# Kernel optimization log

Hardware: AMD Instinct MI355X
Metric: run time of the kernel (lower is better)

Reference implementation:

```python
"""Hybrid interleaved decoder trunk: DEPTH layers with alternating token mixers.

Layer i (i even): forgetting attention (FoX). Layer i (i odd): dilated sliding-window
attention with three (window, dilation) head groups merged by softmax denominators.
Every layer is a Conformer-style macaron: half-step SwiGLU -> token mixer -> half-step
SwiGLU. Each sub-layer has pre-RMSNorm plus adaLN shift/scale/gate from the conditioning c.

Inputs:  x (BATCH, SEQ, D_MODEL) f32, c (BATCH, D_MODEL) f32, positions (BATCH, SEQ) int32,
         plus per-layer parameters.
Output:  (BATCH, SEQ, D_MODEL).
"""
import jax, jax.numpy as jnp
from jax import lax

D_MODEL = 1024
BATCH = 8
SEQ = 4096
DEPTH = 4

N_MIXERS = 2
HEAD_DIM = 64
FOX_HEADS = D_MODEL // HEAD_DIM
DIL_HEADS = D_MODEL // HEAD_DIM
DIL_CONFIGS = ((128, 1), (512, 4), (2048, 16))
N_DIL_GROUPS = len(DIL_CONFIGS)
ROPE_THETA = 500000.0
ROPE_DIM = HEAD_DIM // 4
D_FF = 2816
Q_BLOCK = 128
EPS = 1e-6
MACARON_WEIGHT = 0.5
N_SUBLAYERS = 3
N_FOX_LAYERS = (DEPTH + 1) // 2
N_DIL_LAYERS = DEPTH // 2
FOX_IN = 3 * FOX_HEADS * HEAD_DIM + FOX_HEADS
DIL_IN = N_DIL_GROUPS * 3 * DIL_HEADS * HEAD_DIM


def rms_norm(x, g):
    xf = x.astype(jnp.float32)
    y = xf * lax.rsqrt(jnp.mean(xf * xf, axis=-1, keepdims=True) + EPS)
    return (y * g.astype(jnp.float32)).astype(x.dtype)


def modulate(h, shift, scale):
    return h * (1.0 + scale[:, None, :]) + shift[:, None, :]


def swiglu(h, w_gate, w_up, w_down):
    return (jax.nn.silu(h @ w_gate) * (h @ w_up)) @ w_down


def rope_tables(positions):
    half = ROPE_DIM // 2
    inv_freq = ROPE_THETA ** (-(jnp.arange(half, dtype=jnp.float32) * 2.0 / ROPE_DIM))
    ang = positions.astype(jnp.float32)[..., None] * inv_freq
    return jnp.cos(ang)[:, :, None, :], jnp.sin(ang)[:, :, None, :]


def apply_rope(x, cos, sin):
    half = ROPE_DIM // 2
    xr = x[..., :ROPE_DIM].astype(jnp.float32)
    x1, x2 = xr[..., :half], xr[..., half:]
    rot = jnp.concatenate([x1 * cos - x2 * sin, x2 * cos + x1 * sin], axis=-1).astype(x.dtype)
    return jnp.concatenate([rot, x[..., ROPE_DIM:]], axis=-1)


def fox_attention(h, w_in, b_f, q_gain, k_gain, w_out):
    """Forgetting attention: causal softmax with logit[t,s] += sum_{s<j<=t} log f_j, QK-norm, no rotary."""
    B, S, _ = h.shape
    H, hd = FOX_HEADS, HEAD_DIM
    proj = h @ w_in
    qkv = proj[..., : 3 * H * hd].reshape(B, S, 3, H, hd)
    f_logit = proj[..., 3 * H * hd:].astype(jnp.float32) + b_f.astype(jnp.float32)
    q = rms_norm(qkv[:, :, 0], q_gain).transpose(0, 2, 1, 3)
    k = rms_norm(qkv[:, :, 1], k_gain).transpose(0, 2, 1, 3)
    v = qkv[:, :, 2].transpose(0, 2, 1, 3)
    cum = jnp.cumsum(jax.nn.log_sigmoid(f_logit), axis=1).transpose(0, 2, 1)
    scale = hd ** -0.5
    outs = []
    for blk in range(S // Q_BLOCK):
        q0 = blk * Q_BLOCK
        kv_len = q0 + Q_BLOCK
        logits = jnp.einsum("bhqd,bhkd->bhqk", q[:, :, q0:kv_len], k[:, :, :kv_len]).astype(jnp.float32) * scale
        logits = logits + cum[:, :, q0:kv_len, None] - cum[:, :, None, :kv_len]
        q_idx = q0 + jnp.arange(Q_BLOCK)
        k_idx = jnp.arange(kv_len)
        mask = k_idx[None, :] <= q_idx[:, None]
        logits = jnp.where(mask[None, None], logits, -jnp.inf)
        p = jax.nn.softmax(logits, axis=-1).astype(v.dtype)
        outs.append(jnp.einsum("bhqk,bhkd->bhqd", p, v[:, :, :kv_len]))
    o = jnp.concatenate(outs, axis=2).transpose(0, 2, 1, 3).reshape(B, S, H * hd)
    return o @ w_out


def dilated_group(q, k, v, window, dilation):
    """Causal dilated window: query t attends t, t-d, t-2d, ..., t-window (keys gathered by stride).
    Returns output (B,S,H,hd) and log softmax denominator (B,S,H)."""
    B, S, H, hd = q.shape
    n_keys = window // dilation + 1
    offsets = dilation * jnp.arange(n_keys)
    scale = hd ** -0.5

    def block_fn(q0):
        qb = lax.dynamic_slice_in_dim(q, q0, Q_BLOCK, axis=1)
        t = q0 + jnp.arange(Q_BLOCK)
        idx = t[:, None] - offsets[None, :]
        valid = idx >= 0
        idx_c = jnp.maximum(idx, 0)
        kb = jnp.take(k, idx_c, axis=1)
        vb = jnp.take(v, idx_c, axis=1)
        logits = jnp.einsum("bqhd,bqkhd->bhqk", qb, kb).astype(jnp.float32) * scale
        logits = jnp.where(valid[None, None], logits, -jnp.inf)
        lse = jax.nn.logsumexp(logits, axis=-1)
        p = jnp.exp(logits - lse[..., None]).astype(v.dtype)
        ob = jnp.einsum("bhqk,bqkhd->bqhd", p, vb)
        return ob, lse

    starts = jnp.arange(S // Q_BLOCK) * Q_BLOCK
    o, lse = lax.map(block_fn, starts)
    o = o.transpose(1, 0, 2, 3, 4).reshape(B, S, H, hd)
    lse = lse.transpose(1, 0, 3, 2).reshape(B, S, H)
    return o, lse


def dilated_attention(h, cos, sin, w_in, q_gain, k_gain, w_out):
    """LongNet-style mixture of dilations; groups merged per head slot by softmax denominators."""
    B, S, _ = h.shape
    H, hd = DIL_HEADS, HEAD_DIM
    proj = (h @ w_in).reshape(B, S, N_DIL_GROUPS, 3, H, hd)
    outs, lses = [], []
    for g, (window, dilation) in enumerate(DIL_CONFIGS):
        q = apply_rope(rms_norm(proj[:, :, g, 0], q_gain[g]), cos, sin)
        k = apply_rope(rms_norm(proj[:, :, g, 1], k_gain[g]), cos, sin)
        o, lse = dilated_group(q, k, proj[:, :, g, 2], window, dilation)
        outs.append(o)
        lses.append(lse)
    alpha = jax.nn.softmax(jnp.stack(lses, axis=0), axis=0)
    o = jnp.sum(alpha[..., None] * jnp.stack(outs, axis=0).astype(jnp.float32), axis=0).astype(h.dtype)
    return o.reshape(B, S, H * hd) @ w_out


def setup_inputs(seed: int = 0) -> dict:
    key = jax.random.key(seed)
    ks = jax.random.split(key, 20)
    D = D_MODEL
    nrm = jax.random.normal
    x = nrm(ks[0], (BATCH, SEQ, D), jnp.float32)
    c = nrm(ks[1], (BATCH, D), jnp.float32)
    offs = jax.random.randint(ks[2], (BATCH, 1), 0, 4096, dtype=jnp.int32)
    positions = (offs + jnp.arange(SEQ, dtype=jnp.int32)[None, :]).astype(jnp.int32)
    mod_w = nrm(ks[3], (DEPTH, D, N_SUBLAYERS * 3 * D), jnp.float32) * (0.5 * D ** -0.5)
    mod_b = nrm(ks[4], (DEPTH, N_SUBLAYERS * 3 * D), jnp.float32) * 0.01
    norm_g = 1.0 + 0.02 * nrm(ks[5], (DEPTH, N_SUBLAYERS, D), jnp.float32)
    ffn_w_gate = nrm(ks[6], (DEPTH, 2, D, D_FF), jnp.float32) * D ** -0.5
    ffn_w_up = nrm(ks[7], (DEPTH, 2, D, D_FF), jnp.float32) * D ** -0.5
    ffn_w_down = nrm(ks[8], (DEPTH, 2, D_FF, D), jnp.float32) * D_FF ** -0.5
    fox_w_in = nrm(ks[9], (N_FOX_LAYERS, D, FOX_IN), jnp.float32) * D ** -0.5
    fox_b_f = jax.random.uniform(ks[10], (N_FOX_LAYERS, FOX_HEADS), jnp.float32, 1.0, 6.0)
    fox_q_g = 1.0 + 0.02 * nrm(ks[11], (N_FOX_LAYERS, HEAD_DIM), jnp.float32)
    fox_k_g = 1.0 + 0.02 * nrm(ks[12], (N_FOX_LAYERS, HEAD_DIM), jnp.float32)
    fox_w_out = nrm(ks[13], (N_FOX_LAYERS, FOX_HEADS * HEAD_DIM, D), jnp.float32) * (FOX_HEADS * HEAD_DIM) ** -0.5
    dil_w_in = nrm(ks[14], (N_DIL_LAYERS, D, DIL_IN), jnp.float32) * D ** -0.5
    dil_q_g = 1.0 + 0.02 * nrm(ks[15], (N_DIL_LAYERS, N_DIL_GROUPS, HEAD_DIM), jnp.float32)
    dil_k_g = 1.0 + 0.02 * nrm(ks[16], (N_DIL_LAYERS, N_DIL_GROUPS, HEAD_DIM), jnp.float32)
    dil_w_out = nrm(ks[17], (N_DIL_LAYERS, DIL_HEADS * HEAD_DIM, D), jnp.float32) * (DIL_HEADS * HEAD_DIM) ** -0.5
    return {"x": x, "c": c, "positions": positions, "mod_w": mod_w, "mod_b": mod_b,
            "norm_g": norm_g, "ffn_w_gate": ffn_w_gate, "ffn_w_up": ffn_w_up,
            "ffn_w_down": ffn_w_down, "fox_w_in": fox_w_in, "fox_b_f": fox_b_f,
            "fox_q_g": fox_q_g, "fox_k_g": fox_k_g, "fox_w_out": fox_w_out,
            "dil_w_in": dil_w_in, "dil_q_g": dil_q_g, "dil_k_g": dil_k_g, "dil_w_out": dil_w_out}


def reference(x, c, positions, mod_w, mod_b, norm_g, ffn_w_gate, ffn_w_up, ffn_w_down,
              fox_w_in, fox_b_f, fox_q_g, fox_k_g, fox_w_out,
              dil_w_in, dil_q_g, dil_k_g, dil_w_out):
    B = x.shape[0]
    D = x.shape[-1]
    cos, sin = rope_tables(positions)
    c_act = jax.nn.silu(c)
    for i in range(DEPTH):
        mod = (c_act @ mod_w[i] + mod_b[i]).reshape(B, N_SUBLAYERS, 3, D)
        shift, scale, gate = mod[:, :, 0], mod[:, :, 1], mod[:, :, 2]
        h = modulate(rms_norm(x, norm_g[i, 0]), shift[:, 0], scale[:, 0])
        x = x + MACARON_WEIGHT * gate[:, 0, None, :] * swiglu(h, ffn_w_gate[i, 0], ffn_w_up[i, 0], ffn_w_down[i, 0])
        h = modulate(rms_norm(x, norm_g[i, 1]), shift[:, 1], scale[:, 1])
        j = i // N_MIXERS
        if i % N_MIXERS == 0:
            y = fox_attention(h, fox_w_in[j], fox_b_f[j], fox_q_g[j], fox_k_g[j], fox_w_out[j])
        else:
            y = dilated_attention(h, cos, sin, dil_w_in[j], dil_q_g[j], dil_k_g[j], dil_w_out[j])
        x = x + gate[:, 1, None, :] * y
        h = modulate(rms_norm(x, norm_g[i, 2]), shift[:, 2], scale[:, 2])
        x = x + MACARON_WEIGHT * gate[:, 2, None, :] * swiglu(h, ffn_w_gate[i, 1], ffn_w_up[i, 1], ffn_w_down[i, 1])
    return x
```

## Files before the change

kernel.hip:

```cpp
#include <hip/hip_runtime.h>
#include <hip/hip_cooperative_groups.h>
#include <cstdio>
#include <cstdint>
#include <cmath>
namespace cg = cooperative_groups;
namespace pg8 {
#define PG8_LAS __attribute__((address_space(3)))
typedef unsigned short bf16_t;
typedef short bf16x8 __attribute__((ext_vector_type(8)));
typedef float f32x4 __attribute__((ext_vector_type(4)));
typedef unsigned u32x4 __attribute__((ext_vector_type(4)));
constexpr int BM = 256, BK = 64, HALF = 128, HTB = HALF * BK * 2  , STAGE_BYTES = 8 * HTB, NXCD = 8, WGM = 8;

__host__ __device__ __forceinline__ int lds_byte(int r, int c) { const int st = (r >> 4) * 2 + (c >> 5), rr = r & 15, cc = c & 31, ob = rr * 64 + cc * 2; return st * 1024 + (ob ^ (((ob >> 9) & 1) << 5)); }
__host__ __device__ __forceinline__ void stage_rc(int b, int& R, int& C) { const int st = b / 1024, sb = b % 1024, swz = sb ^ (((sb >> 9) & 1) << 5); R = (st >> 1) * 16 + swz / 64; C = (st & 1) * 32 + (swz % 64) / 2; }
__host__ __device__ __forceinline__ int perm32(int rho) { const int n = rho >> 4, i = rho & 15; return 8 * (i >> 2) + 4 * n + (i & 3); }

struct Unit { int pm, pn; };
struct Gemm { const bf16_t* A; const bf16_t* Bt; int M, N, K; };

struct StaticOrder {
    int nM, nN, nwg, G, c;
    __host__ __device__ void init(int M, int N, int G_, int c_) { nM = M / BM; nN = N / BM; nwg = nM * nN; G = G_; c = c_; }
    __host__ __device__ bool next(int i, Unit& u) const {
// ... 106 lines not shown
                    const float rstd = 1.0f / sqrtf(ss * (1.0f / 64.0f) + 1e-6f);
#pragma unroll
                    for (int bj = 0; bj < 2; ++bj)
#pragma unroll
                        for (int n = 0; n < 2; ++n) v[bj][n] = v[bj][n] * rstd * gv[bj][n];
                    if (!fox) {
#pragma unroll
                        for (int n = 0; n < 2; ++n) {
                            const f32x4 c = *(const f32x4*)(cs + (size_t)row * 8 + 4 * n), s = *(const f32x4*)(sn + (size_t)row * 8 + 4 * n);
                            f32x4 oth;
#pragma unroll
                            for (int e = 0; e < 4; ++e) oth[e] = __shfl_xor(v[0][n][e], 16);
                            const f32x4 r0 = v[0][n] * c - oth * s, r1 = v[0][n] * c + oth * s;
                            v[0][n] = (fq == 0) ? r0 : ((fq == 1) ? r1 : v[0][n]);
                        }
                    }
                    bf16_t* rowp = base + (size_t)row * pitch + cw;
#pragma unroll
                    for (int bj = 0; bj < 2; ++bj) {
                        const f32x4 v0 = v[bj][0], v1 = v[bj][1];
                        u32x4 w; w.x = cvt_pk_bf16(v0[0], v0[1]); w.y = cvt_pk_bf16(v0[2], v0[3]); w.z = cvt_pk_bf16(v1[0], v1[1]); w.w = cvt_pk_bf16(v1[2], v1[3]);
                        *(u32x4*)(rowp + bj * 32) = w;
                    }
                }
        }
    }
};

struct EpiAny {
    static constexpr bool PERM = true, AFTER_DRAIN = false;
    int kind; EpiSwiGLU s; EpiResid r; EpiQKV q;
    __device__ __forceinline__ void operator()(const f32x4 (&acc)[2][2][4][2], const Unit& u, int wr, int wc, int fr, int fq) const {
        if (kind == 0) s(acc, u, wr, wc, fr, fq); else if (kind == 1) r(acc, u, wr, wc, fr, fq); else q(acc, u, wr, wc, fr, fq);
    }
};
template <class Epi, class Sched, bool ALIGN_EPI = false, bool SP2 = false>
__device__ __forceinline__ void gemm_phase(PG8_LAS unsigned char* lds, const Gemm g, const Sched& S, const Epi& E) {
    int tid_ = threadIdx.x; asm volatile("" : "+v"(tid_)); const int tid = tid_, wid = __builtin_amdgcn_readfirstlane(tid >> 6), lane = tid & 63, wr = wid >> 2, wc = wid & 3, fr = lane & 15, fq = lane >> 4;
    const int K = g.K, nt = K / BK;
    unsigned voffA[2], voffB[2];
#pragma unroll
    for (int i = 0; i < 2; ++i) { int R, C; stage_rc(tid * 16 + i * 8192, R, C); const int Rb = Epi::PERM ? ((R & ~31) + perm32(R & 31)) : R;
        voffA[i] = (unsigned)(R * K + C) * 2u; voffB[i] = (unsigned)(Rb * K + C) * 2u; }
    const size_t kstep = (size_t)(BK * 2);
    const size_t hstep = (size_t)HALF * K * 2;
    const size_t tstep = 2 * hstep;
    const unsigned ldsw = (unsigned)wid * 1024u;
    const int aoff = lds_byte(wr * 64 + fr, fq * 8), boff = lds_byte(wc * 32 + fr, fq * 8);
#define PG8_SA(b, h) (((b) * 2 + (h)) * HTB)
#define PG8_SB(b, h) ((4 + (b) * 2 + (h)) * HTB)
#define PG8_STAGE(bufoff, gbase, voff) do { _Pragma("unroll") for (int _i = 0; _i < 2; ++_i) \
        __builtin_amdgcn_global_load_lds((const unsigned*)((const char*)(gbase) + (voff)[_i]), (PG8_LAS unsigned*)(lds + (bufoff) + ldsw + _i * 8192), 16, 0, 0); } while (0)
#define PG8_LDA(dst, b, h) do { _Pragma("unroll") for (int m = 0; m < 4; ++m) _Pragma("unroll") for (int k = 0; k < 2; ++k) dst[m][k] = *(const PG8_LAS bf16x8*)(lds + PG8_SA(b, h) + aoff + m * 2048 + k * 1024); } while (0)
#define PG8_LDB(dst, b, h) do { _Pragma("unroll") for (int n = 0; n < 2; ++n) _Pragma("unroll") for (int k = 0; k < 2; ++k) dst[n][k] = *(const PG8_LAS bf16x8*)(lds + PG8_SB(b, h) + boff + n * 2048 + k * 1024); } while (0)
#define PG8_MMA(ai, bj, At, Bt) do { __builtin_amdgcn_s_setprio(1); _Pragma("unroll") for (int m = 0; m < 4; ++m) _Pragma("unroll") for (int n = 0; n < 2; ++n) _Pragma("unroll") for (int k = 0; k < 2; ++k) \
        acc[ai][bj][m][n] = __builtin_amdgcn_mfma_f32_16x16x32_bf16(Bt[n][k], At[m][k], acc[ai][bj][m][n], 0, 0, 0); __builtin_amdgcn_s_setprio(0); } while (0)
#define PG8_WAIT_V(n) asm volatile("s_waitcnt vmcnt(" #n ")" ::: "memory")
#define PG8_WAIT_L(n) asm volatile("s_waitcnt lgkmcnt(" #n ")" ::: "memory")
#define PG8_BAR __builtin_amdgcn_s_barrier()
#define PG8_SCHED __builtin_amdgcn_sched_barrier(0)
    Unit cur, nxt; int ui = 0;
    if (!S.next(0, cur)) return;
    f32x4 acc[2][2][4][2];
#pragma unroll
    for (int a = 0; a < 2; ++a)
#pragma unroll
        for (int b = 0; b < 2; ++b)
#pragma unroll
            for (int m = 0; m < 4; ++m)
#pragma unroll
                for (int n = 0; n < 2; ++n) acc[a][b][m][n] = (f32x4){0.f, 0.f, 0.f, 0.f};
    bf16x8 At[4][2], B0[2][2], B1[2][2];
    const char* cA = (const char*)g.A + (size_t)cur.pm * tstep; const char* cB = (const char*)g.Bt + (size_t)cur.pn * tstep;
    S.a_ready(cur);
    if constexpr (SP2) {
        PG8_STAGE(PG8_SB(0, 0), cB, voffB); PG8_STAGE(PG8_SB(0, 1), cB + hstep, voffB); PG8_STAGE(PG8_SA(0, 0), cA, voffA); PG8_STAGE(PG8_SA(0, 1), cA + hstep, voffA);
        if (wr == 1) PG8_BAR;
        PG8_WAIT_V(2); PG8_BAR;
        PG8_STAGE(PG8_SB(1, 0), cB + kstep, voffB); PG8_STAGE(PG8_SA(1, 0), cA + kstep, voffA); PG8_STAGE(PG8_SB(1, 1), cB + hstep + kstep, voffB);
        PG8_WAIT_V(6); PG8_BAR;
    } else {
        PG8_STAGE(PG8_SB(0, 0), cB, voffB); PG8_STAGE(PG8_SA(0, 0), cA, voffA); PG8_STAGE(PG8_SB(0, 1), cB + hstep, voffB); PG8_STAGE(PG8_SA(0, 1), cA + hstep, voffA);
        if (wr == 1) PG8_BAR;
        PG8_WAIT_V(4); PG8_BAR;
        PG8_STAGE(PG8_SB(1, 0), cB + kstep, voffB); PG8_STAGE(PG8_SA(1, 0), cA + kstep, voffA); PG8_STAGE(PG8_SB(1, 1), cB + hstep + kstep, voffB);
        PG8_WAIT_V(6); PG8_BAR;
    }
    for (;;) {
        const bool has_next = S.next(ui + 1, nxt);
        const char* nA = has_next ? (const char*)g.A + (size_t)nxt.pm * tstep : cA; const char* nB = has_next ? (const char*)g.Bt + (size_t)nxt.pn * tstep : cB;
        for (int t = 0; t < nt; t += 2) {
            const bool last = (t == nt - 2);
            const char* a1 = cA + (size_t)(t + 1) * kstep;
            const char* a2 = last ? nA : cA + (size_t)(t + 2) * kstep; const char* b2 = last ? nB : cB + (size_t)(t + 2) * kstep;
            const char* a3 = a2 + kstep; const char* b3 = b2 + kstep;
            if (last && has_next) S.a_ready(nxt);
            if constexpr (SP2) {
            PG8_LDB(B0, 0, 0); PG8_LDB(B1, 0, 1); PG8_SCHED; PG8_LDA(At, 0, 0); PG8_STAGE(PG8_SA(1, 1), a1 + hstep, voffA);
            PG8_WAIT_V(8); PG8_WAIT_L(0); PG8_BAR; PG8_MMA(0, 0, At, B0); PG8_MMA(0, 1, At, B1); PG8_BAR; PG8_SCHED;
            PG8_LDA(At, 0, 1); PG8_STAGE(PG8_SB(0, 0), b2, voffB); PG8_STAGE(PG8_SB(0, 1), b2 + hstep, voffB); PG8_STAGE(PG8_SA(0, 0), a2, voffA);
            PG8_WAIT_V(8); PG8_WAIT_L(0); PG8_BAR; PG8_MMA(1, 0, At, B0); PG8_MMA(1, 1, At, B1); PG8_BAR; PG8_SCHED;
            PG8_LDB(B0, 1, 0); PG8_LDB(B1, 1, 1); PG8_SCHED; PG8_LDA(At, 1, 0); PG8_STAGE(PG8_SA(0, 1), a2 + hstep, voffA);
            PG8_WAIT_V(8); PG8_WAIT_L(0); PG8_BAR; PG8_MMA(0, 0, At, B0); PG8_MMA(0, 1, At, B1); PG8_BAR; PG8_SCHED;
            PG8_LDA(At, 1, 1); PG8_STAGE(PG8_SB(1, 0), b3, voffB); PG8_STAGE(PG8_SB(1, 1), b3 + hstep, voffB); PG8_STAGE(PG8_SA(1, 0), a3, voffA);
            PG8_WAIT_V(8); PG8_WAIT_L(0); PG8_BAR; PG8_MMA(1, 0, At, B0); PG8_MMA(1, 1, At, B1); PG8_BAR; PG8_SCHED;
            } else {
            PG8_LDB(B0, 0, 0); PG8_SCHED; PG8_LDA(At, 0, 0); PG8_STAGE(PG8_SA(1, 1), a1 + hstep, voffA);
            PG8_WAIT_L(8); PG8_BAR; PG8_WAIT_L(0); PG8_MMA(0, 0, At, B0); PG8_BAR; PG8_SCHED;
            PG8_LDB(B1, 0, 1); PG8_STAGE(PG8_SB(0, 0), b2, voffB);
            PG8_BAR; PG8_WAIT_L(0); PG8_MMA(0, 1, At, B1); PG8_BAR;
            PG8_LDA(At, 0, 1); PG8_STAGE(PG8_SA(0, 0), a2, voffA);
            PG8_BAR; PG8_WAIT_L(0); PG8_MMA(1, 0, At, B0); PG8_BAR; PG8_SCHED;
            PG8_STAGE(PG8_SB(0, 1), b2 + hstep, voffB);
            PG8_WAIT_V(6); PG8_BAR; PG8_MMA(1, 1, At, B1); PG8_BAR;
            PG8_LDB(B0, 1, 0); PG8_SCHED; PG8_LDA(At, 1, 0); PG8_STAGE(PG8_SA(0, 1), a2 + hstep, voffA);
            PG8_WAIT_L(8); PG8_BAR; PG8_WAIT_L(0); PG8_MMA(0, 0, At, B0); PG8_BAR; PG8_SCHED;
            PG8_LDB(B1, 1, 1); PG8_STAGE(PG8_SB(1, 0), b3, voffB);
            PG8_BAR; PG8_WAIT_L(0); PG8_MMA(0, 1, At, B1); PG8_BAR;
            PG8_LDA(At, 1, 1); PG8_STAGE(PG8_SA(1, 0), a3, voffA);
            PG8_BAR; PG8_WAIT_L(0); PG8_MMA(1, 0, At, B0); PG8_BAR; PG8_SCHED;
            PG8_STAGE(PG8_SB(1, 1), b3 + hstep, voffB);
            PG8_WAIT_V(6); PG8_BAR; PG8_MMA(1, 1, At, B1); PG8_BAR;
            }
        }
        if constexpr (ALIGN_EPI) { if (wr == 0) PG8_BAR; }
        if constexpr (!Epi::AFTER_DRAIN) { E(acc, cur, wr, wc, fr, fq); S.done(cur); }
        if (!has_next) break;
#pragma unroll
        for (int a = 0; a < 2; ++a)
#pragma unroll
            for (int b = 0; b < 2; ++b)
#pragma unroll
                for (int m = 0; m < 4; ++m)
#pragma unroll
                    for (int n = 0; n < 2; ++n) acc[a][b][m][n] = (f32x4){0.f, 0.f, 0.f, 0.f};
        cur = nxt; cA = nA; cB = nB; ++ui;
        if constexpr (ALIGN_EPI) { if (wr == 1) PG8_BAR; }
    }
    PG8_WAIT_V(0);
    if constexpr (!ALIGN_EPI) { if (wr == 0) PG8_BAR; }
    PG8_BAR;
    if constexpr (Epi::AFTER_DRAIN) { E.fused(acc, cur, wr, wc, fr, fq, lds, wid, lane); S.done(cur); }
#undef PG8_SA
#undef PG8_SB
#undef PG8_STAGE
#undef PG8_LDA
#undef PG8_LDB
#undef PG8_MMA
#undef PG8_WAIT_V
#undef PG8_WAIT_L
#undef PG8_BAR
#undef PG8_SCHED
}
}
namespace att {
#define LAS __attribute__((address_space(3)))
typedef unsigned short bf16_t;
typedef short bf16x8 __attribute__((ext_vector_type(8)));
typedef short s16x4 __attribute__((ext_vector_type(4)));
typedef short v4i16_t __attribute__((ext_vector_type(4)));
typedef float f32x4 __attribute__((ext_vector_type(4)));
typedef float f32x16 __attribute__((ext_vector_type(16)));
typedef unsigned u32x4 __attribute__((ext_vector_type(4)));
constexpr int KOFF = 0, VOFF = 16384, CUM_OFF = 32768, WSF_OFF = 49152, PF_OFF = 51200;
constexpr float LOG2E = 1.4426950408889634f;
__device__ __forceinline__ int crow(int r, int hi) { return (r & 3) + 8 * (r >> 2) + 4 * hi; }
__device__ __forceinline__ unsigned cvtpk(float lo, float hi) { unsigned r; asm volatile("v_cvt_pk_bf16_f32 %0, %1, %2" : "=v"(r) : "v"(lo), "v"(hi)); return r; }
__device__ __forceinline__ s16x4 vtr(const LAS unsigned char* p) { return __builtin_bit_cast(s16x4, __builtin_amdgcn_ds_read_tr16_b64_v4i16((LAS v4i16_t*)p)); }

struct Unit {
    const bf16_t* Q; const bf16_t* K; const bf16_t* V; bf16_t* O;
    long stride;
    int q0, t_lo, t_hi, window;
    int bias;
    float* lse; long lse_stride;
};

__device__ __forceinline__ void unit_run(LAS unsigned char* lds, const Unit& U) {
    int tid_ = threadIdx.x; asm volatile("" : "+v"(tid_)); const int tid = tid_, lane = tid & 63, r32 = lane & 31, hi = lane >> 5;
    const int wid = __builtin_amdgcn_readfirstlane(tid >> 6);
    const int srow = tid >> 3, sch = tid & 7;
    const bf16_t* kg = U.K + (long)srow * U.stride + sch * 8;
    const bf16_t* vg = U.V + (long)srow * U.stride + sch * 8;
    const int kst = KOFF + sch * 1024 + srow * 16;
    const int vst = VOFF + (sch >> 2) * 4096 + srow * 64 + (sch & 3) * 16;
    const int uq = U.q0 + wid * 32 + r32;
    bf16x8 qr[4];
#pragma unroll
    for (int d0 = 0; d0 < 4; ++d0) qr[d0] = *(const bf16x8*)(U.Q + (long)uq * U.stride + d0 * 16 + hi * 8);
    float m = -1e30f, l = 0.f;
    f32x16 o0, o1;
#pragma unroll
    for (int r = 0; r < 16; ++r) { o0[r] = 0.f; o1[r] = 0.f; }
    LAS float* wsf = (LAS float*)(lds + WSF_OFF) + wid * 64;
    const LAS float* cumL = (const LAS float*)(lds + CUM_OFF);
    const int wq_lo = U.q0 + wid * 32, wq_hi = wq_lo + 31;
    u32x4 kreg, vreg;
    {
        const long go = (long)U.t_lo * 64 * U.stride;
        kreg = *(const u32x4*)(kg + go); vreg = *(const u32x4*)(vg + go);
        *(LAS u32x4*)(lds + kst) = kreg; *(LAS u32x4*)(lds + vst) = vreg;
    }
    const LAS unsigned char* vp0 = lds + VOFF + ((lane >> 4) & 1) * 32 + (lane & 3) * 8 + (4 * hi + ((lane & 15) >> 2)) * 64;
    const LAS unsigned char* kp0 = lds + KOFF + hi * 1024 + r32 * 16;
    for (int t = U.t_lo; t < U.t_hi; ++t) {
        const int cur = (t - U.t_lo) & 1;
        const bool more = (t + 1 < U.t_hi);
        if (more) { const long go = (long)(t + 1) * 64 * U.stride; kreg = *(const u32x4*)(kg + go); vreg = *(const u32x4*)(vg + go); }
        __syncthreads();
        const bool need = (64 * t <= wq_hi) && (64 * t + 63 >= wq_lo - U.window);
        if (need) {
            const LAS unsigned char* kb = kp0 + cur * 8192;
            f32x16 p0, p1;
#pragma unroll
            for (int r = 0; r < 16; ++r) { p0[r] = 0.f; p1[r] = 0.f; }
#pragma unroll
            for (int d0 = 0; d0 < 4; ++d0) {
                const bf16x8 b0 = *(const LAS bf16x8*)(kb + d0 * 2048), b1 = *(const LAS bf16x8*)(kb + d0 * 2048 + 512);
                p0 = __builtin_amdgcn_mfma_f32_32x32x16_bf16(b0, qr[d0], p0, 0, 0, 0);
                p1 = __builtin_amdgcn_mfma_f32_32x32x16_bf16(b1, qr[d0], p1, 0, 0, 0);
            }
            if (U.bias) {
#pragma unroll
                for (int g = 0; g < 4; ++g) {
                    const f32x4 c0 = *(const LAS f32x4*)(cumL + 64 * t + 8 * g + 4 * hi), c1 = *(const LAS f32x4*)(cumL + 64 * t + 32 + 8 * g + 4 * hi);
#pragma unroll
                    for (int e = 0; e < 4; ++e) { p0[4 * g + e] += c0[e]; p1[4 * g + e] += c1[e]; }
                }
            }
            const bool need_mask = (64 * t + 63 > wq_lo) || (64 * t < wq_hi - U.window);
            if (need_mask) {
                const int lo_ok = uq - U.window;
#pragma unroll
                for (int r = 0; r < 16; ++r) {
                    const int kv = 64 * t + crow(r, hi);
                    if (kv > uq || kv < lo_ok) p0[r] = -INFINITY;
                    if (kv + 32 > uq || kv + 32 < lo_ok) p1[r] = -INFINITY;
                }
            }
            float mx = fmaxf(p0[0], p1[0]);
#pragma unroll
            for (int r = 1; r < 16; ++r) mx = fmaxf(mx, fmaxf(p0[r], p1[r]));
            mx = fmaxf(mx, __shfl_xor(mx, 32));
            const float mn = fmaxf(m, mx);
            const float alpha = __builtin_amdgcn_exp2f(m - mn);
            m = mn;
            float rs = 0.f;
#pragma unroll
            for (int r = 0; r < 16; ++r) { p0[r] = __builtin_amdgcn_exp2f(p0[r] - mn); p1[r] = __builtin_amdgcn_exp2f(p1[r] - mn); rs += p0[r] + p1[r]; }
            l = l * alpha + rs;
            if (hi == 0) wsf[r32] = alpha;
#pragma unroll
            for (int g = 0; g < 4; ++g) {
                const f32x4 a = *(const LAS f32x4*)(wsf + 8 * g + 4 * hi);
#pragma unroll
                for (int e = 0; e < 4; ++e) { o0[4 * g + e] *= a[e]; o1[4 * g + e] *= a[e]; }
            }
            u32x4 pw[4];
#pragma unroll
            for (int c = 0; c < 4; ++c) {
                pw[0][c] = cvtpk(p0[2 * c], p0[2 * c + 1]); pw[1][c] = cvtpk(p0[8 + 2 * c], p0[8 + 2 * c + 1]);
                pw[2][c] = cvtpk(p1[2 * c], p1[2 * c + 1]); pw[3][c] = cvtpk(p1[8 + 2 * c], p1[8 + 2 * c + 1]);
            }
            const LAS unsigned char* vp = vp0 + cur * 8192;
#pragma unroll
            for (int ks = 0; ks < 4; ++ks) {
                const s16x4 a0 = vtr(vp + ks * 1024), a1 = vtr(vp + ks * 1024 + 512), c0 = vtr(vp + 4096 + ks * 1024), c1 = vtr(vp + 4096 + ks * 1024 + 512);
                const bf16x8 pa = __builtin_bit_cast(bf16x8, pw[ks]);
                const bf16x8 v0 = (bf16x8){a0[0], a0[1], a0[2], a0[3], a1[0], a1[1], a1[2], a1[3]};
                const bf16x8 v1 = (bf16x8){c0[0], c0[1], c0[2], c0[3], c1[0], c1[1], c1[2], c1[3]};
                o0 = __builtin_amdgcn_mfma_f32_32x32x16_bf16(pa, v0, o0, 0, 0, 0);
                o1 = __builtin_amdgcn_mfma_f32_32x32x16_bf16(pa, v1, o1, 0, 0, 0);
            }
        }
        if (more) { *(LAS u32x4*)(lds + kst + (cur ^ 1) * 8192) = kreg; *(LAS u32x4*)(lds + vst + (cur ^ 1) * 8192) = vreg; }
    }
    l += __shfl_xor(l, 32);
    if (hi == 0) { wsf[32 + r32] = l; if (U.lse) U.lse[(long)uq * U.lse_stride] = m + __builtin_amdgcn_logf(l); }
    bf16_t* Ow = U.O + (long)(U.q0 + wid * 32) * U.stride;
#pragma unroll
    for (int g = 0; g < 4; ++g) {
        const f32x4 lv = *(const LAS f32x4*)(wsf + 32 + 8 * g + 4 * hi);
#pragma unroll
        for (int e = 0; e < 4; ++e) {
            const int r = 4 * g + e; const float rl = 1.0f / lv[e];
            bf16_t* op = Ow + (long)crow(r, hi) * U.stride + r32;
            const unsigned w0 = cvtpk(o0[r] * rl, 0.f), w1 = cvtpk(o1[r] * rl, 0.f);
            op[0] = (bf16_t)(w0 & 0xffffu); op[32] = (bf16_t)(w1 & 0xffffu);
        }
    }
}
#undef LAS
}
#define LAS __attribute__((address_space(3)))
typedef unsigned short bf16_t;
typedef float f32x4 __attribute__((ext_vector_type(4)));
typedef unsigned u32x4 __attribute__((ext_vector_type(4)));
typedef unsigned u32x2 __attribute__((ext_vector_type(2)));

constexpr int NB = 8, SEQ = 4096, DM = 1024, MT = NB * SEQ, FF = 2816, NH = 16, MODN = 9216;
constexpr int NTHREADS = 512, NWAVES = 8;
constexpr float LOG2E = 1.4426950408889634f;
constexpr size_t MiB = (size_t)1 << 20;
constexpr size_t WS_MOD = 1 * MiB, WS_COS = 3 * MiB, WS_SIN = 4 * MiB, WS_CUM = 5 * MiB, WS_CHT = 7 * MiB, WS_LSE = 8 * MiB;
constexpr size_t WS_W = 16 * MiB, FFN_BLK = (size_t)(2 * FF * DM + DM * FF) * 2, FFN_DOWN_OFF = (size_t)2 * FF * DM * 2;
constexpr size_t WS_FOXIN = WS_W + 8 * FFN_BLK, FOXIN_SZ = (size_t)3072 * DM * 2;
constexpr size_t WS_FOXOUT = WS_FOXIN + 2 * FOXIN_SZ, OUT_SZ = (size_t)DM * DM * 2;
constexpr size_t WS_DILIN = WS_FOXOUT + 2 * OUT_SZ, DILIN_SZ = (size_t)9216 * DM * 2;
constexpr size_t WS_DILOUT = WS_DILIN + 2 * DILIN_SZ;
constexpr size_t WS_H = WS_DILOUT + 2 * OUT_SZ;
constexpr size_t WS_BIG = WS_H + (size_t)MT * DM * 2;
constexpr size_t WS_END = WS_BIG + (size_t)(MT / 2) * 9216 * 2;
static_assert(WS_W + 8 * FFN_BLK == 148 * MiB && WS_H == 204 * MiB && WS_END == 556 * MiB, "workspace map");
constexpr int LDS_BYTES = 147456;

__device__ __forceinline__ unsigned f2bf(float f) { unsigned u = __builtin_bit_cast(unsigned, f); return (u + 0x7fffu + ((u >> 16) & 1u)) >> 16; }
__device__ __forceinline__ unsigned pk2(float lo, float hi) { return f2bf(lo) | (f2bf(hi) << 16); }
__device__ __forceinline__ float bflo(unsigned w) { return __builtin_bit_cast(float, w << 16); }
__device__ __forceinline__ float bfhi(unsigned w) { return __builtin_bit_cast(float, w & 0xffff0000u); }
__device__ __forceinline__ float wave_sum(float v) {
#pragma unroll
    for (int o = 1; o < 64; o <<= 1) v += __shfl_xor(v, o);
    return v;
}

__device__ __forceinline__ int fresh_tid() { int t = threadIdx.x; asm volatile("" : "+v"(t)); return t; }
struct Args { const void* in[18]; float* out; unsigned char* ws; int ph_lo, ph_hi; };

__device__ __forceinline__ int map_row(int kind, int n0) {
    if (kind == 0) return n0;
    if (kind == 1) return 256 * (n0 >> 7) + (n0 & 127);
    if (kind == 2) return 256 * (n0 >> 7) + 128 + (n0 & 127);
    return (n0 & ~255) + 128 * ((n0 >> 5) & 1) + 32 * ((n0 >> 6) & 3);
}
__device__ __forceinline__ void conv_item(const float* W, int K, int Npitch, int nblk, bf16_t* WT, int kind, LAS float* scr, int item, int lane) {
    const int kb = item / nblk, nb = item % nblk, k0 = 64 * kb, n0 = 32 * nb;
    const int drow0 = map_row(kind, n0);
#pragma unroll 8
    for (int i = 0; i < 32; ++i) { const int kk = 2 * i + (lane >> 5); scr[kk * 33 + (lane & 31)] = W[(size_t)(k0 + kk) * Npitch + n0 + (lane & 31)]; }
    asm volatile("s_waitcnt lgkmcnt(0)" ::: "memory");
    const int c = lane & 7;
#pragma unroll
    for (int j = 0; j < 4; ++j) { const int n = (lane >> 3) + 8 * j; const LAS float* s = scr + (8 * c) * 33 + n;
        u32x4 o; o.x = pk2(s[0 * 33], s[1 * 33]); o.y = pk2(s[2 * 33], s[3 * 33]); o.z = pk2(s[4 * 33], s[5 * 33]); o.w = pk2(s[6 * 33], s[7 * 33]);
        *(u32x4*)(WT + (size_t)(drow0 + n) * K + k0 + 8 * c) = o; }
    asm volatile("s_waitcnt lgkmcnt(0)" ::: "memory");
}

template <class AT> __device__ __forceinline__ void prologue_phase(AT& a, LAS unsigned char* lds) {
    const int tid = fresh_tid(), lane = tid & 63, wid = __builtin_amdgcn_readfirstlane(tid >> 6);
    const int G = gridDim.x, bid = blockIdx.x;
    unsigned char* ws = a.ws;
    {
        const float* c = (const float*)a.in[1]; const float* mod_w = (const float*)a.in[3]; const float* mod_b = (const float*)a.in[4];
        float* modbuf = (float*)(ws + WS_MOD);
        LAS float* cact = (LAS float*)lds;
        LAS float* red = (LAS float*)(lds + 32768);
        for (int e = tid; e < NB * DM; e += NTHREADS) { const int b = e >> 10, k = e & 1023; const float v = c[e]; cact[k * 8 + b] = v / (1.0f + __expf(-v)); }
        __syncthreads();
        for (int task = bid; task < 4 * 144; task += G) {
            const int i = task / 144, n0 = (task % 144) * 64, n = n0 + lane;
            float acc[8];
#pragma unroll
            for (int b = 0; b < 8; ++b) acc[b] = 0.f;
            const float* wp = mod_w + ((size_t)i * DM + 128 * wid) * MODN + n;
#pragma unroll 4
            for (int kk = 0; kk < 128; ++kk) {
                const float wv = wp[(size_t)kk * MODN];
                const f32x4 c0 = *(const LAS f32x4*)(cact + (128 * wid + kk) * 8), c1 = *(const LAS f32x4*)(cact + (128 * wid + kk) * 8 + 4);
                acc[0] += c0[0] * wv; acc[1] += c0[1] * wv; acc[2] += c0[2] * wv; acc[3] += c0[3] * wv;
                acc[4] += c1[0] * wv; acc[5] += c1[1] * wv; acc[6] += c1[2] * wv; acc[7] += c1[3] * wv;
            }
#pragma unroll
            for (int b = 0; b < 8; ++b) red[(wid * 8 + b) * 64 + lane] = acc[b];
            __syncthreads();
            {
                const int b = tid >> 6; float s = 0.f;
#pragma unroll
                for (int w = 0; w < 8; ++w) s += red[(w * 8 + b) * 64 + lane];
                s += mod_b[(size_t)i * MODN + n];
                const int sidx = n / 3072, j = (n >> 10) % 3;
                if (j == 1) s += 1.0f;
                if (j == 2 && sidx != 1) s *= 0.5f;
                modbuf[((size_t)i * NB + b) * MODN + n] = s;
            }
            __syncthreads();
        }
    }
    __syncthreads();
    {
        const int* pos = (const int*)a.in[2];
        float* cs = (float*)(ws + WS_COS); float* sn = (float*)(ws + WS_SIN);
        for (int e = bid * NTHREADS + tid; e < MT * 8; e += G * NTHREADS) {
            const int i = e & 7;
            const float invf = (i == 0) ? 1.0f : (i == 1) ? 0.1939227432012558f : (i == 2) ? 0.03760603070259094f : (i == 3) ? 0.007292664609849453f
                             : (i == 4) ? 0.0014142135623842478f : (i == 5) ? 0.00027424818836152554f : (i == 6) ? 5.3182957344688475e-05f : 1.0313385246263351e-05f;
            const float ang = (float)pos[e >> 3] * invf;
            const double rev = (double)ang * 0.15915494309189535;
            const float fr = (float)(rev - floor(rev));
            cs[e] = __builtin_amdgcn_cosf(fr); sn[e] = __builtin_amdgcn_sinf(fr);
        }
    }
    {
        LAS float* scr = (LAS float*)(lds + wid * 16384);
        const float* wg = (const float*)a.in[6]; const float* wu = (const float*)a.in[7]; const float* wd = (const float*)a.in[8];
        const float* fin = (const float*)a.in[9]; const float* fout = (const float*)a.in[13];
        const float* din = (const float*)a.in[14]; const float* dout = (const float*)a.in[17];
        const int gw = bid * NWAVES + wid, NGW = G * NWAVES;
        constexpr int I_FFN = 1408, I_FIN = 1536, I_OUT = 512, I_DIN = 4608;
        constexpr int NITEMS = 8 * 3 * I_FFN + 2 * I_FIN + 2 * I_OUT + 2 * I_DIN + 2 * I_OUT;
        for (int it = gw; it < NITEMS; it += NGW) {
            int r = it;
            if (r < 8 * 3 * I_FFN) {
                const int f = r / (3 * I_FFN); r -= f * 3 * I_FFN; const int w3 = r / I_FFN; r -= w3 * I_FFN;
                bf16_t* gu = (bf16_t*)(ws + WS_W + (size_t)f * FFN_BLK);
                if (w3 == 0) conv_item(wg + (size_t)f * DM * FF, DM, FF, FF / 32, gu, 1, scr, r, lane);
                else if (w3 == 1) conv_item(wu + (size_t)f * DM * FF, DM, FF, FF / 32, gu, 2, scr, r, lane);
                else conv_item(wd + (size_t)f * FF * DM, FF, DM, DM / 32, (bf16_t*)(ws + WS_W + (size_t)f * FFN_BLK + FFN_DOWN_OFF), 0, scr, r, lane);
                continue;
            }
            r -= 8 * 3 * I_FFN;
            if (r < 2 * I_FIN) { const int j = r / I_FIN; r -= j * I_FIN; conv_item(fin + (size_t)j * DM * 3088, DM, 3088, 96, (bf16_t*)(ws + WS_FOXIN + (size_t)j * FOXIN_SZ), 3, scr, r, lane); continue; }
            r -= 2 * I_FIN;
            if (r < 2 * I_OUT) { const int j = r / I_OUT; r -= j * I_OUT; conv_item(fout + (size_t)j * DM * DM, DM, DM, 32, (bf16_t*)(ws + WS_FOXOUT + (size_t)j * OUT_SZ), 0, scr, r, lane); continue; }
            r -= 2 * I_OUT;
            if (r < 2 * I_DIN) { const int j = r / I_DIN; r -= j * I_DIN; conv_item(din + (size_t)j * DM * 9216, DM, 9216, 288, (bf16_t*)(ws + WS_DILIN + (size_t)j * DILIN_SZ), 3, scr, r, lane); continue; }
            r -= 2 * I_DIN;
            { const int j = r / I_OUT; r -= j * I_OUT; conv_item(dout + (size_t)j * DM * DM, DM, DM, 32, (bf16_t*)(ws + WS_DILOUT + (size_t)j * OUT_SZ), 0, scr, r, lane); }
        }
    }
}

template <bool FOX>
__device__ __forceinline__ void norm_phase(LAS unsigned char* lds, const float* xin, const float* g, const float* sc1p, const float* shift, bf16_t* hout,
                                           const float* wf_src, const float* bfv, float* cumloc, float* chtot) {
    const int tid = fresh_tid(), lane = tid & 63, wid = __builtin_amdgcn_readfirstlane(tid >> 6);
    const int G = gridDim.x;
    LAS float* wfL = (LAS float*)lds;
    if (FOX) {
        for (int k = tid; k < DM; k += NTHREADS) {
            const float* src = wf_src + (size_t)k * 3088;
#pragma unroll
            for (int q = 0; q < 4; ++q) { const f32x4 v = *(const f32x4*)(src + 4 * q);
#pragma unroll
                for (int e = 0; e < 4; ++e) wfL[(4 * q + e) * DM + k] = v[e]; }
        }
        __syncthreads();
    }
    for (int chunk = blockIdx.x; chunk < MT / 128; chunk += G) {
        const int b = chunk >> 5;
        const int row_base = chunk * 128 + wid * 16;
        f32x4 A[4], Bc[4];
#pragma unroll
        for (int j = 0; j < 4; ++j) {
            const int col = 4 * lane + 256 * j;
            A[j] = *(const f32x4*)(g + col) * *(const f32x4*)(sc1p + (size_t)b * MODN + col);
            Bc[j] = *(const f32x4*)(shift + (size_t)b * MODN + col);
        }
        float run = 0.f;
#pragma unroll 1
        for (int rg = 0; rg < 4; ++rg) {
            f32x4 hv[4][4];
#pragma unroll
            for (int rr = 0; rr < 4; ++rr) {
                const float* xr = xin + (size_t)(row_base + rg * 4 + rr) * DM + 4 * lane;
#pragma unroll
                for (int j = 0; j < 4; ++j) hv[rr][j] = *(const f32x4*)(xr + 256 * j);
            }
#pragma unroll
            for (int rr = 0; rr < 4; ++rr) {
                float ss = 0.f;
#pragma unroll
                for (int j = 0; j < 4; ++j) { const f32x4 t = hv[rr][j] * hv[rr][j]; ss += (t[0] + t[1]) + (t[2] + t[3]); }
                ss = wave_sum(ss);
                const float rstd = 1.0f / sqrtf(ss * (1.0f / DM) + 1e-6f);
                bf16_t* orow = hout + (size_t)(row_base + rg * 4 + rr) * DM + 4 * lane;
#pragma unroll
                for (int j = 0; j < 4; ++j) {
                    hv[rr][j] = hv[rr][j] * rstd * A[j] + Bc[j];
                    u32x2 w; w.x = pk2(hv[rr][j][0], hv[rr][j][1]); w.y = pk2(hv[rr][j][2], hv[rr][j][3]);
                    *(u32x2*)(orow + 256 * j) = w;
                }
            }
            if (FOX) {
                float zs[4] = {0.f, 0.f, 0.f, 0.f};
#pragma unroll 1
                for (int hh = 0; hh < 16; ++hh) {
                    f32x4 wv[4];
#pragma unroll
                    for (int j = 0; j < 4; ++j) wv[j] = *(const LAS f32x4*)(wfL + hh * DM + 4 * lane + 256 * j);
#pragma unroll
                    for (int rr = 0; rr < 4; ++rr) {
                        float s = 0.f;
#pragma unroll
                        for (int j = 0; j < 4; ++j) { const f32x4 t = hv[rr][j] * wv[j]; s += (t[0] + t[1]) + (t[2] + t[3]); }
                        s = wave_sum(s);
                        zs[rr] = ((lane & 15) == hh) ? s : zs[rr];
                    }
                }
                const float bfl = bfv[lane & 15];
                float* cp = cumloc + ((size_t)(b * NH + (lane & 15))) * SEQ + (chunk & 31) * 128 + wid * 16 + rg * 4;
#pragma unroll
                for (int rr = 0; rr < 4; ++rr) {
                    const float z = zs[rr] + bfl;
                    const float ls = -(fmaxf(-z, 0.f) + log1pf(__expf(-fabsf(z))));
                    run += ls;
                    if (lane < 16) cp[rr] = run;
                }
            }
        }
        if (FOX) { if (lane < 16) chtot[(b * NH + lane) * 256 + (chunk & 31) * 8 + wid] = run; }
    }
}

__device__ __forceinline__ void merge_phase(const bf16_t* qkv, const float* lse, bf16_t* hout) {
    const int tid = fresh_tid(), lane = tid & 63, wid = tid >> 6;
    const int gw = blockIdx.x * NWAVES + wid, NGW = gridDim.x * NWAVES;
    const int head = lane >> 2;
    for (int row = gw; row < MT / 2; row += NGW) {
        float ls[3], w[3];
#pragma unroll
        for (int g = 0; g < 3; ++g) ls[g] = lse[((size_t)row * 3 + g) * NH + head];
        const float mx = fmaxf(ls[0], fmaxf(ls[1], ls[2]));
        float sw = 0.f;
#pragma unroll
        for (int g = 0; g < 3; ++g) { w[g] = __builtin_amdgcn_exp2f(ls[g] - mx); sw += w[g]; }
        const float inv = 1.0f / sw;
        float acc[16];
#pragma unroll
        for (int e = 0; e < 16; ++e) acc[e] = 0.f;
#pragma unroll
        for (int g = 0; g < 3; ++g) {
            const u32x4* p = (const u32x4*)(qkv + (size_t)row * 9216 + g * 3072 + 16 * lane);
            const u32x4 v0 = p[0], v1 = p[1]; const float wg = w[g] * inv;
#pragma unroll
            for (int e = 0; e < 4; ++e) { acc[2 * e] += wg * bflo(v0[e]); acc[2 * e + 1] += wg * bfhi(v0[e]); acc[8 + 2 * e] += wg * bflo(v1[e]); acc[8 + 2 * e + 1] += wg * bfhi(v1[e]); }
        }
        u32x4 o0, o1;
#pragma unroll
        for (int e = 0; e < 4; ++e) { o0[e] = pk2(acc[2 * e], acc[2 * e + 1]); o1[e] = pk2(acc[8 + 2 * e], acc[8 + 2 * e + 1]); }
        u32x4* op = (u32x4*)(hout + (size_t)row * DM + 16 * lane);
        op[0] = o0; op[1] = o1;
    }
}

__device__ __forceinline__ void fox_attn_phase(LAS unsigned char* lds, bf16_t* Qb, const bf16_t* Kb, const bf16_t* Vb, const float* cumloc, const float* chtot) {
    const int tid = fresh_tid(), lane = tid & 63;
    const int G = gridDim.x;
    LAS float* cumL = (LAS float*)(lds + att::CUM_OFF);
    LAS float* pfL = (LAS float*)(lds + att::PF_OFF);
    LAS float* wtL = (LAS float*)(lds + att::PF_OFF + 1024);
    for (int i = 0;; ++i) {
        const int id = i * G + blockIdx.x; if (id >= NB * NH * 16) break;
        const int bh = id & 127, jj = id >> 7, qb = jj ^ ((jj >> 1) & 1);
        __syncthreads();
        {
            float v = (tid < 256) ? chtot[bh * 256 + tid] : 0.f; const float own = v;
#pragma unroll
            for (int off = 1; off < 64; off <<= 1) { const float t = __shfl_up(v, off); if (lane >= off) v += t; }
            if (lane == 63 && tid < 256) wtL[tid >> 6] = v;
            __syncthreads();
            float pre = 0.f;
            for (int w = 0; w < (tid >> 6); ++w) pre += (w < 4) ? wtL[w] : 0.f;
            if (tid < 256) pfL[tid] = v - own + pre;
        }
        __syncthreads();
        const int nk = qb * 256 + 256;
        for (int s = tid; s < nk; s += NTHREADS) cumL[s] = -(cumloc[(size_t)bh * SEQ + s] + pfL[s >> 4]) * LOG2E;
        att::Unit U;
        const size_t base = (size_t)(bh >> 4) * SEQ * DM + (size_t)(bh & 15) * 64;
        U.Q = Qb + base; U.K = Kb + base; U.V = Vb + base; U.O = Qb + base; U.stride = DM;
        U.q0 = qb * 256; U.t_lo = 0; U.t_hi = 4 * qb + 4; U.window = 1 << 30; U.bias = 1; U.lse = nullptr; U.lse_stride = 0;
        att::unit_run(lds, U);
    }
}
__device__ __forceinline__ void dil_attn_phase(LAS unsigned char* lds, bf16_t* qkv, float* lse) {
    const int G = gridDim.x;
    for (int i = 0;; ++i) {
        const int id = i * G + blockIdx.x; if (id >= 4 * NH * 48) break;
        const int sub = id & 15, g = (id >> 4) % 3, h = (id / 48) & 15, bl = id / 768;
        int d, rho, blk;
        if (g == 0) { d = 1; rho = 0; blk = sub; } else if (g == 1) { d = 4; rho = sub >> 2; blk = sub & 3; } else { d = 16; rho = sub; blk = 0; }
        __syncthreads();
        att::Unit U;
        const size_t rowl = (size_t)bl * SEQ + rho;
        bf16_t* qp = qkv + rowl * 9216 + (size_t)g * 3072 + h * 64;
        U.Q = qp; U.K = qp + 1024; U.V = qp + 2048; U.O = qp; U.stride = (long)d * 9216;
        U.q0 = blk * 256; U.t_lo = (4 * blk - 2 > 0) ? 4 * blk - 2 : 0; U.t_hi = 4 * blk + 4; U.window = 128; U.bias = 0;
        U.lse = lse + (rowl * 3 + g) * NH + h; U.lse_stride = (long)d * 48;
        att::unit_run(lds, U);
    }
}

#ifndef PMASK
#define PMASK 255
#endif
enum { OP_NORM = 0, OP_GU = 1, OP_DOWN = 2, OP_QKV = 3, OP_ATT = 4, OP_OUT = 5, OP_PROJ = 6, OP_DATT = 7, OP_MERGE = 8 };
constexpr int N_PHASES = 1 + 2 * 10 + 2 * 14;

typedef const Args __attribute__((address_space(4))) CArgs;
__device__ __forceinline__ CArgs& fresh_args() { unsigned long long p = (unsigned long long)__builtin_amdgcn_kernarg_segment_ptr(); asm volatile("" : "+s"(p)); return *(CArgs*)p; }
__device__ __forceinline__ void run_phase(LAS unsigned char* lds, int ph) {
    CArgs& a = fresh_args();
    if (ph == 0) { if (PMASK & 1) prologue_phase(a, lds); return; }
    int p = ph - 1, layer = 0, n;
    for (;;) { n = (layer & 1) ? 14 : 10; if (p < n) break; p -= n; ++layer; }
    const bool dil = (layer & 1) != 0; const int j = layer >> 1;
    int op, sub, hb = 0, ffn = 0;
    if (p < 3) { sub = 0; ffn = 0; op = p; }
    else if (p >= n - 3) { sub = 2; ffn = 1; op = p - (n - 3); }
    else { sub = 1; const int q = p - 3;
        if (!dil) op = (q == 0) ? OP_NORM : (q == 1) ? OP_QKV : (q == 2) ? OP_ATT : OP_OUT;
        else if (q == 0) op = OP_NORM; else if (q == 7) op = OP_OUT; else { hb = (q - 1) / 3; const int r = (q - 1) % 3; op = (r == 0) ? OP_PROJ : (r == 1) ? OP_DATT : OP_MERGE; } }
    unsigned char* ws = a.ws;
    const float* x0 = (const float*)a.in[0];
    float* xo = a.out;
    const bool first = (layer == 0 && sub == 0);
    const float* xin = first ? x0 : (const float*)xo;
    const float* modl = (const float*)(ws + WS_MOD) + (size_t)layer * NB * MODN + (size_t)sub * 3 * DM;
    bf16_t* HB = (bf16_t*)(ws + WS_H);
    bf16_t* BIG = (bf16_t*)(ws + WS_BIG);
    const int G = gridDim.x, bid = blockIdx.x;
    const int f = layer * 2 + ffn;
    if (op == OP_NORM && (PMASK & 2)) {
        const float* g = (const float*)a.in[5] + (size_t)(layer * 3 + sub) * DM;
        if (sub == 1 && !dil)
            norm_phase<true>(lds, xin, g, modl + DM, modl, HB, (const float*)a.in[9] + (size_t)j * DM * 3088 + 3072, (const float*)a.in[10] + j * NH, (float*)(ws + WS_CUM), (float*)(ws + WS_CHT));
        else
            norm_phase<false>(lds, xin, g, modl + DM, modl, HB, nullptr, nullptr, nullptr, nullptr);
    } else if ((op == OP_GU || op == OP_DOWN || op == OP_OUT || op == OP_QKV || op == OP_PROJ) && (PMASK & 4)) {
        pg8::Gemm gm; pg8::StaticOrder S; pg8::EpiAny E;
        E.kind = 0; E.s.Hd = BIG; E.r.xin = xin; E.r.xout = xo; E.r.coef = modl + 2 * DM;
        E.q.out = BIG; E.q.fox = 1; E.q.qg = nullptr; E.q.kg = nullptr; E.q.cs = nullptr; E.q.sn = nullptr;
        if (op == OP_GU) { gm = pg8::Gemm{HB, (const bf16_t*)(ws + WS_W + (size_t)f * FFN_BLK), MT, 2 * FF, DM}; E.kind = 0; }
        else if (op == OP_DOWN) { gm = pg8::Gemm{BIG, (const bf16_t*)(ws + WS_W + (size_t)f * FFN_BLK + FFN_DOWN_OFF), MT, DM, FF}; E.kind = 1; }
        else if (op == OP_OUT) { E.kind = 1;
            if (!dil) gm = pg8::Gemm{BIG, (const bf16_t*)(ws + WS_FOXOUT + (size_t)j * OUT_SZ), MT, DM, DM};
            else gm = pg8::Gemm{HB, (const bf16_t*)(ws + WS_DILOUT + (size_t)j * OUT_SZ), MT, DM, DM}; }
        else if (op == OP_QKV) { E.kind = 2;
            gm = pg8::Gemm{HB, (const bf16_t*)(ws + WS_FOXIN + (size_t)j * FOXIN_SZ), MT, 3072, DM};
            E.q.qg = (const float*)a.in[11] + j * 64; E.q.kg = (const float*)a.in[12] + j * 64; }
        else { E.kind = 2; E.q.fox = 0;
            gm = pg8::Gemm{HB + (size_t)hb * (MT / 2) * DM, (const bf16_t*)(ws + WS_DILIN + (size_t)j * DILIN_SZ), MT / 2, 9216, DM};
            E.q.qg = (const float*)a.in[15] + j * 192; E.q.kg = (const float*)a.in[16] + j * 192;
            E.q.cs = (const float*)(ws + WS_COS) + (size_t)hb * (MT / 2) * 8; E.q.sn = (const float*)(ws + WS_SIN) + (size_t)hb * (MT / 2) * 8; }
        S.init(gm.M, gm.N, G, bid);
        pg8::gemm_phase<pg8::EpiAny, pg8::StaticOrder, true, true>(lds, gm, S, E);
    } else if (op == OP_ATT && (PMASK & 32)) {
        fox_attn_phase(lds, BIG, BIG + (size_t)MT * DM, BIG + (size_t)2 * MT * DM, (const float*)(ws + WS_CUM), (const float*)(ws + WS_CHT));
    } else if (op == OP_DATT && (PMASK & 64)) {
        dil_attn_phase(lds, BIG, (float*)(ws + WS_LSE));
    } else if (op == OP_MERGE && (PMASK & 128)) {
        merge_phase(BIG, (const float*)(ws + WS_LSE), HB + (size_t)hb * (MT / 2) * DM);
    }
}

#ifndef MK_COOP
#define MK_COOP 1
#endif

__global__ void __launch_bounds__(NTHREADS, 2) mk_fwd(Args a) {
    extern __shared__ __attribute__((aligned(16))) unsigned char lds_raw[];
    LAS unsigned char* lds = (LAS unsigned char*)lds_raw;
    const int lo = fresh_args().ph_lo;
    for (int ph = lo;; ++ph) {
        run_phase(lds, ph);
        if (ph + 1 >= fresh_args().ph_hi) break;
        cg::this_grid().sync();
    }
}

extern "C" void kernel_launch(void* const* d_in, const int* in_sizes, int n_in, void* d_out, int out_size, void* d_ws, size_t ws_size, hipStream_t stream) {
    static int grid = 0;
    if (grid == 0) {
        if (n_in != 18 || out_size != MT * DM || ws_size < WS_END) { fprintf(stderr, "kernel_launch: unexpected shapes (n_in %d, out %d, ws %zu; need ws >= %zu)\n", n_in, out_size, ws_size, (size_t)WS_END); grid = -1; return; }
        int dev = 0, cus = 0, per_cu = 0;
        if (hipGetDevice(&dev) != hipSuccess || hipDeviceGetAttribute(&cus, hipDeviceAttributeMultiprocessorCount, dev) != hipSuccess) { grid = -1; return; }
        if (hipFuncSetAttribute((const void*)mk_fwd, hipFuncAttributeMaxDynamicSharedMemorySize, LDS_BYTES) != hipSuccess) { fprintf(stderr, "kernel_launch: hipFuncSetAttribute failed\n"); grid = -1; return; }
        if (hipOccupancyMaxActiveBlocksPerMultiprocessor(&per_cu, (const void*)mk_fwd, NTHREADS, LDS_BYTES) != hipSuccess || per_cu < 1) { per_cu = 1; (void)hipGetLastError(); }
        grid = cus * per_cu;
    }
    if (grid < 0) return;
    Args a{};
    for (int i = 0; i < 18; ++i) a.in[i] = d_in[i];
    a.out = (float*)d_out; a.ws = (unsigned char*)d_ws;
#if MK_COOP
    a.ph_lo = 0; a.ph_hi = N_PHASES;
    void* args[] = {&a};
    hipError_t e = hipLaunchCooperativeKernel((const void*)mk_fwd, dim3(grid), dim3(NTHREADS), args, LDS_BYTES, stream);
    if (e != hipSuccess) fprintf(stderr, "cooperative launch failed: %s (grid %d)\n", hipGetErrorString(e), grid);
#else
    for (int ph = 0; ph < N_PHASES; ++ph) {
        a.ph_lo = ph; a.ph_hi = ph + 1;
        hipLaunchKernelGGL(mk_fwd, dim3(grid), dim3(NTHREADS), LDS_BYTES, stream, a);
    }
#endif
}
```

Baseline: 9.671 ms.

## Replace cooperative grid sync with hierarchical per-XCD atomic barrier

```diff
diff --git a/kernel.hip b/kernel.hip
--- a/kernel.hip
+++ b/kernel.hip
@@ -432,6 +432,7 @@
 constexpr int NTHREADS = 512, NWAVES = 8;
 constexpr float LOG2E = 1.4426950408889634f;
 constexpr size_t MiB = (size_t)1 << 20;
+constexpr size_t WS_BAR = 0, WS_BAR_BYTES = 16384;
 constexpr size_t WS_MOD = 1 * MiB, WS_COS = 3 * MiB, WS_SIN = 4 * MiB, WS_CUM = 5 * MiB, WS_CHT = 7 * MiB, WS_LSE = 8 * MiB;
 constexpr size_t WS_W = 16 * MiB, FFN_BLK = (size_t)(2 * FF * DM + DM * FF) * 2, FFN_DOWN_OFF = (size_t)2 * FF * DM * 2;
 constexpr size_t WS_FOXIN = WS_W + 8 * FFN_BLK, FOXIN_SZ = (size_t)3072 * DM * 2;
@@ -720,6 +721,74 @@
         U.lse = lse + (rowl * 3 + g) * NH + h; U.lse_stride = (long)d * 48;
         att::unit_run(lds, U);
     }
+}
+
+#define XB_TMO      128
+#define XB_XCNT(j)  (256  + 64 * (j))
+#define XB_XSUB(j)  (1280 + 64 * (j))
+#define XB_XGEN(j)  (2304 + 64 * (j))
+#define XB_TOP      3328
+#define XB_TOPGEN   3392
+#define XCD_BAR_WORDS 3456
+#define XB_SPIN_CAP (1u << 18)
+
+__device__ __forceinline__ unsigned xb_ld(unsigned* p)              { return __hip_atomic_load(p, __ATOMIC_RELAXED, __HIP_MEMORY_SCOPE_AGENT); }
+__device__ __forceinline__ unsigned xb_add(unsigned* p, unsigned v) { return __hip_atomic_fetch_add(p, v, __ATOMIC_RELAXED, __HIP_MEMORY_SCOPE_AGENT); }
+__device__ __forceinline__ unsigned xb_xcc_id() { return (unsigned)__builtin_amdgcn_s_getreg((3 << 11) | 20) & 0xFu; }
+#define XB_SPIN(cond, bar) do { unsigned _sp = 0; while (cond) { __builtin_amdgcn_s_sleep(1); \
+    if ((++_sp & 255u) == 0u) { if (xb_ld(&(bar)[XB_TMO])) break; if (_sp > XB_SPIN_CAP) { atomicAdd(&(bar)[XB_TMO], 1u); break; } } } } while (0)
+
+struct XcdBarrier {
+    unsigned* bar; unsigned x;
+    volatile LAS unsigned* st;
+};
+
+__device__ __forceinline__ XcdBarrier xcd_barrier_post(unsigned* bar, volatile LAS unsigned* st) {
+    XcdBarrier b; b.bar = bar; b.x = xb_xcc_id(); b.st = st;
+    if (threadIdx.x == 0) (void)xb_add(&bar[XB_XCNT(b.x)], 1u);
+    return b;
+}
+__device__ __forceinline__ void xcd_barrier_complete(unsigned* bar, unsigned x, unsigned& nloc, unsigned& nx) {
+    const unsigned G = gridDim.x * gridDim.y * gridDim.z;
+    unsigned sum, cnt, mine, sp = 0u;
+    for (;;) {
+        sum = 0u; cnt = 0u; mine = 0u;
+#pragma unroll
+        for (unsigned j = 0; j < 16; ++j) { const unsigned c = xb_ld(&bar[XB_XCNT(j)]); sum += c; cnt += (c > 0u) ? 1u : 0u; mine = (j == x) ? c : mine; }
+        if (sum == G) break;
+        __builtin_amdgcn_s_sleep(1);
+        if ((++sp & 255u) == 0u) { if (xb_ld(&bar[XB_TMO])) break; if (sp > XB_SPIN_CAP) { atomicAdd(&bar[XB_TMO], 1u); break; } }
+    }
+    nloc = mine > 0u ? mine : 1u; nx = cnt > 0u ? cnt : 1u;
+}
+
+__device__ __forceinline__ void xcd_barrier(const XcdBarrier& b) {
+    asm volatile("s_waitcnt vmcnt(0)" ::: "memory");
+    __syncthreads();
+    if (threadIdx.x == 0) {
+        unsigned* bar = b.bar;
+        __builtin_amdgcn_s_waitcnt(0);
+        unsigned nloc = b.st[0], nx = b.st[1];
+        if (nloc == 0u) { xcd_barrier_complete(bar, b.x, nloc, nx); b.st[0] = nloc; b.st[1] = nx; }
+        const unsigned old = xb_add(&bar[XB_XSUB(b.x)], 1u);
+        const unsigned gen = old / nloc;
+        if (old + 1u == (gen + 1u) * nloc) {
+            __builtin_amdgcn_fence(__ATOMIC_RELEASE, "agent");
+            asm volatile("s_waitcnt vmcnt(0)" ::: "memory");
+            const unsigned og = xb_add(&bar[XB_TOP], 1u);
+            const unsigned tg = og / nx;
+            if (og + 1u == (tg + 1u) * nx) xb_add(&bar[XB_TOPGEN], 1u);
+            else XB_SPIN(xb_ld(&bar[XB_TOPGEN]) == tg, bar);
+            __builtin_amdgcn_fence(__ATOMIC_ACQUIRE, "agent");
+            xb_add(&bar[XB_XGEN(b.x)], 1u);
+            asm volatile("s_waitcnt vmcnt(0)" ::: "memory");
+        } else {
+            XB_SPIN(xb_ld(&bar[XB_XGEN(b.x)]) == gen, bar);
+            __builtin_amdgcn_fence(__ATOMIC_ACQUIRE, "agent");
+            asm volatile("s_waitcnt vmcnt(0)" ::: "memory");
+        }
+    }
+    __syncthreads();
 }
 
 #ifndef PMASK
@@ -785,6 +854,23 @@
     }
 }
 
+#ifndef REP_MASK
+#define REP_MASK 0
+#endif
+#ifndef SYNC_REP
+#define SYNC_REP 1
+#endif
+__device__ __forceinline__ int phase_op(int ph) {
+    if (ph == 0) return 9;
+    int p = ph - 1, layer = 0, n;
+    for (;;) { n = (layer & 1) ? 14 : 10; if (p < n) break; p -= n; ++layer; }
+    if (p < 3) return p;
+    if (p >= n - 3) return p - (n - 3);
+    const int q = p - 3;
+    if (!(layer & 1)) return (q == 0) ? OP_NORM : (q == 1) ? OP_QKV : (q == 2) ? OP_ATT : OP_OUT;
+    if (q == 0) return OP_NORM; if (q == 7) return OP_OUT;
+    const int r = (q - 1) % 3; return (r == 0) ? OP_PROJ : (r == 1) ? OP_DATT : OP_MERGE;
+}
 #ifndef MK_COOP
 #define MK_COOP 1
 #endif
@@ -792,11 +878,20 @@
 __global__ void __launch_bounds__(NTHREADS, 2) mk_fwd(Args a) {
     extern __shared__ __attribute__((aligned(16))) unsigned char lds_raw[];
     LAS unsigned char* lds = (LAS unsigned char*)lds_raw;
+    volatile LAS unsigned* misc = (volatile LAS unsigned*)(lds + LDS_BYTES - 64);
+    if (threadIdx.x < 16) misc[threadIdx.x] = 0u;
+    __syncthreads();
+    XcdBarrier bar = xcd_barrier_post((unsigned*)(fresh_args().ws + WS_BAR), misc);
     const int lo = fresh_args().ph_lo;
     for (int ph = lo;; ++ph) {
+#if REP_MASK
+        const int nrep = ((REP_MASK >> phase_op(ph)) & 1) ? 2 : 1;
+        for (int rep = 0; rep < nrep; ++rep) { run_phase(lds, ph); __syncthreads(); }
+#else
         run_phase(lds, ph);
+#endif
         if (ph + 1 >= fresh_args().ph_hi) break;
-        cg::this_grid().sync();
+        for (int sr = 0; sr < SYNC_REP; ++sr) { if (ph == lo) cg::this_grid().sync(); else xcd_barrier(bar); }
     }
 }
 
@@ -815,6 +910,7 @@
     for (int i = 0; i < 18; ++i) a.in[i] = d_in[i];
     a.out = (float*)d_out; a.ws = (unsigned char*)d_ws;
 #if MK_COOP
+    if (hipMemsetAsync((char*)d_ws + WS_BAR, 0, WS_BAR_BYTES, stream) != hipSuccess) { fprintf(stderr, "kernel_launch: memset failed\n"); return; }
     a.ph_lo = 0; a.ph_hi = N_PHASES;
     void* args[] = {&a};
     hipError_t e = hipLaunchCooperativeKernel((const void*)mk_fwd, dim3(grid), dim3(NTHREADS), args, LDS_BYTES, stream);
```

Measured after the change: 8.976 ms. 1.08x faster.
